# Kernel optimization log

Measured on AMD Instinct MI355X. Metric: run time of the kernel, lower is better.

The kernel has to match this reference:

```python
"""Hybrid diffusion/flow-matching backbone block over latent tokens with a context prefix.

One trunk layer (DEPTH) in the parallel-branch style (Griffin/Hawk-type merge):
  latent sub-layer 1: h = adaLN(RMSNorm(x)); ONE combined projection h @ w_in whose columns
     feed (a) bidirectional multi-scale retention (RetNet, chunkwise-recurrent form, 2-D axial
     rotary on q/k, per-head RMS group norm, swish output gate), (b) chunked gMLP spatial
     gating (u * (W_s LN(v) + b), W_s a full 128x128 position mixer per channel group), and
     (c) one per-channel sigmoid merge gate per branch; each branch is projected to D_MODEL,
     merged by the gates, then ONE output projection; gated residual add.
  latent sub-layer 2: adaLN(RMSNorm(x)) -> SwiGLU FFN; gated residual add.
  final RMSNorm.
Context tokens share the layer weights, are modulated by c_ctx, and only read context; the
retention latent scans start from the final context states of their own direction.

Inputs: x (BATCH, SEQ, D_MODEL), c (BATCH, D_MODEL), ctx (BATCH, CTX_LEN, D_MODEL),
c_ctx (D_MODEL,), per-layer weights stacked on a leading DEPTH axis.
Output: latent stream (BATCH, SEQ, D_MODEL).
"""
import jax, jax.numpy as jnp
from jax import lax

D_MODEL = 2048
BATCH = 8
SEQ = 2048
DEPTH = 1

CTX_LEN = 256
GRID_W = 64
RET_HEADS = 8
RET_DK = 256
RET_DV = 256
RET_QK = RET_HEADS * RET_DK
RET_VW = RET_HEADS * RET_DV
RET_CHUNK = 128
ROPE_FREQS = RET_DK // 4
ROPE_BASE = 10000.0
SG_GROUPS = 8
SG_CHUNK = 128
SG_WIDTH = 2048
SG_GD = SG_WIDTH // SG_GROUPS
FFN_HIDDEN = -(-8 * D_MODEL // (3 * 256)) * 256
EPS = 1e-6
Q_OFF = 0
K_OFF = Q_OFF + RET_QK
V_OFF = K_OFF + RET_QK
G_OFF = V_OFF + RET_VW
U_OFF = G_OFF + RET_VW
VS_OFF = U_OFF + SG_WIDTH
GR_OFF = VS_OFF + SG_WIDTH
GS_OFF = GR_OFF + D_MODEL
D_IN = GS_OFF + D_MODEL


F32 = jnp.float32


def rmsnorm(x, g):
    xf = x.astype(F32)
    y = xf * lax.rsqrt(jnp.mean(xf * xf, axis=-1, keepdims=True) + EPS)
    return (y * g.astype(F32)).astype(x.dtype)


def layernorm(x, g, b):
    xf = x.astype(F32)
    mu = jnp.mean(xf, axis=-1, keepdims=True)
    var = jnp.mean(jnp.square(xf - mu), axis=-1, keepdims=True)
    y = (xf - mu) * lax.rsqrt(var + EPS)
    return (y * g.astype(F32) + b.astype(F32)).astype(x.dtype)


def adaln(cond, w_mod, b_mod):
    return jnp.split(jax.nn.silu(cond) @ w_mod + b_mod, 6, axis=-1)


def modulate(h, shift, scale):
    return h * (1.0 + scale) + shift


def rope_tables(L):
    rows = L // GRID_W
    row = jnp.repeat(jnp.arange(rows), GRID_W)
    col = jnp.tile(jnp.arange(GRID_W), rows)
    freq = ROPE_BASE ** (-jnp.arange(ROPE_FREQS, dtype=F32) / ROPE_FREQS)
    ang = jnp.stack([row, col], axis=-1).astype(F32)[:, :, None] * freq
    return jnp.cos(ang), jnp.sin(ang)


def apply_rope(x, cos, sin):
    B, L, H, Dk = x.shape
    xb = x.reshape(B, L, H, 2, 2, ROPE_FREQS)
    x1, x2 = xb[..., 0, :], xb[..., 1, :]
    c = cos[None, :, None]
    s = sin[None, :, None]
    return jnp.stack([x1 * c - x2 * s, x2 * c + x1 * s], axis=-2).reshape(B, L, H, Dk).astype(x.dtype)


def log_decay(logit):
    return -jax.nn.softplus(-logit.astype(F32))


def retention_scan(q, k, v, lg, s0, include_diag):
    B, H, L, _ = q.shape
    Dv = v.shape[-1]
    C = RET_CHUNK
    n = L // C

    def chunks(t):
        return jnp.moveaxis(t.reshape(B, H, n, C, t.shape[-1]), 2, 0)

    idx = jnp.arange(C, dtype=F32)
    diff = idx[:, None] - idx[None, :]
    mask = (diff >= 0) if include_diag else (diff > 0)
    decay_in = jnp.where(mask, jnp.exp(lg[:, None, None] * jnp.maximum(diff, 0.0)), 0.0)
    q_dec = jnp.exp(lg[:, None] * (idx + 1.0))[None, :, :, None]
    k_dec = jnp.exp(lg[:, None] * (C - 1.0 - idx))[None, :, :, None]
    c_dec = jnp.exp(lg * C)[None, :, None, None]

    def step(S, qkv):
        qc, kc, vc = qkv
        scores = jnp.einsum('bhid,bhjd->bhij', qc, kc) * decay_in
        out = (jnp.einsum('bhij,bhje->bhie', scores, vc)
               + jnp.einsum('bhid,bhde->bhie', qc, S) * q_dec)
        S = S * c_dec + jnp.einsum('bhjd,bhje->bhde', kc * k_dec, vc)
        return S, out

    _, out = lax.scan(step, s0, (chunks(q), chunks(k), chunks(v)))
    return jnp.moveaxis(out, 0, 2).reshape(B, H, L, Dv)


def bidirectional_retention(q, k, v, lg_f, lg_b, s_f, s_b):
    q, k, v = (jnp.swapaxes(t.astype(F32), 1, 2) for t in (q, k, v))
    flip = lambda t: jnp.flip(t, axis=2)
    fwd = retention_scan(q, k, v, lg_f, s_f, True)
    bwd = flip(retention_scan(flip(q), flip(k), flip(v), lg_b, s_b, False))
    return jnp.swapaxes(fwd + bwd, 1, 2)


def context_states(k, v, lg_f, lg_b):
    Lc = k.shape[2]
    j = jnp.arange(Lc, dtype=F32)
    w_f = jnp.exp(lg_f[:, None] * (Lc - 1.0 - j))[None, :, :, None]
    w_b = jnp.exp(lg_b[:, None] * j)[None, :, :, None]
    s_f = jnp.einsum('bhld,bhle->bhde', k * w_f, v)
    s_b = jnp.einsum('bhld,bhle->bhde', k * w_b, v)
    return s_f, s_b


def spatial_gating(u, vs, ln_g, ln_b, w_s, b_s):
    B, L, _ = u.shape
    n = L // SG_CHUNK
    vn = layernorm(vs, ln_g, ln_b).reshape(B, n, SG_CHUNK, SG_GROUPS, SG_GD)
    mixed = jnp.einsum('gij,bnjgd->bnigd', w_s, vn) + b_s.T[None, None, :, :, None]
    return u * mixed.reshape(B, L, SG_WIDTH)


def token_mixer(h, s_f, s_b, rope, w_in, lg_f, lg_b, sg_ln_g, sg_ln_b, sg_w, sg_b,
                w_ret_o, w_sg_o, w_out):
    B, L, _ = h.shape
    p = h @ w_in
    q = p[..., Q_OFF:K_OFF].reshape(B, L, RET_HEADS, RET_DK)
    k = p[..., K_OFF:V_OFF].reshape(B, L, RET_HEADS, RET_DK) * (RET_DK ** -0.5)
    v = p[..., V_OFF:G_OFF].reshape(B, L, RET_HEADS, RET_DV)
    g_ret = p[..., G_OFF:U_OFF]
    u = jax.nn.gelu(p[..., U_OFF:VS_OFF])
    vs = jax.nn.gelu(p[..., VS_OFF:GR_OFF])
    gate_r = jax.nn.sigmoid(p[..., GR_OFF:GS_OFF].astype(F32))
    gate_s = jax.nn.sigmoid(p[..., GS_OFF:D_IN].astype(F32))
    if rope is not None:
        q = apply_rope(q, *rope)
        k = apply_rope(k, *rope)
    ret = bidirectional_retention(q, k, v, lg_f, lg_b, s_f, s_b)
    ret = ret * lax.rsqrt(jnp.mean(ret * ret, axis=-1, keepdims=True) + EPS)
    ret = ret.reshape(B, L, RET_VW) * jax.nn.silu(g_ret)
    y_ret = ret @ w_ret_o
    y_sg = spatial_gating(u, vs, sg_ln_g, sg_ln_b, sg_w, sg_b) @ w_sg_o
    return (gate_r * y_ret + gate_s * y_sg) @ w_out


def swiglu(h, w_ffn_in, w_ffn_out):
    a, b = jnp.split(h @ w_ffn_in, 2, axis=-1)
    return (jax.nn.silu(a) * b) @ w_ffn_out


def setup_inputs(seed: int = 0) -> dict:
    key = jax.random.key(seed)
    ks = jax.random.split(key, 24)
    nrm = lambda k, shape, s: jax.random.normal(k, shape, F32) * s
    base_logit = jnp.log(2.0 ** (5.0 + jnp.arange(RET_HEADS, dtype=F32)) - 1.0)
    return {
        "x": nrm(ks[0], (BATCH, SEQ, D_MODEL), 1.0),
        "c": nrm(ks[1], (BATCH, D_MODEL), 1.0),
        "ctx": nrm(ks[2], (BATCH, CTX_LEN, D_MODEL), 1.0),
        "c_ctx": nrm(ks[3], (D_MODEL,), 1.0),
        "w_mod": nrm(ks[4], (DEPTH, D_MODEL, 6 * D_MODEL), 0.5 * D_MODEL ** -0.5),
        "b_mod": nrm(ks[5], (DEPTH, 6 * D_MODEL), 0.01),
        "norm1_g": 1.0 + nrm(ks[6], (DEPTH, D_MODEL), 0.02),
        "w_in": nrm(ks[7], (DEPTH, D_MODEL, D_IN), D_MODEL ** -0.5),
        "ret_decay_fwd": base_logit[None] + nrm(ks[8], (DEPTH, RET_HEADS), 0.1),
        "ret_decay_bwd": base_logit[None] + nrm(ks[9], (DEPTH, RET_HEADS), 0.1),
        "sg_ln_g": 1.0 + nrm(ks[10], (DEPTH, SG_WIDTH), 0.02),
        "sg_ln_b": nrm(ks[11], (DEPTH, SG_WIDTH), 0.02),
        "sg_w": nrm(ks[12], (DEPTH, SG_GROUPS, SG_CHUNK, SG_CHUNK), 0.5 * SG_CHUNK ** -0.5),
        "sg_b": 1.0 + nrm(ks[13], (DEPTH, SG_GROUPS, SG_CHUNK), 0.02),
        "w_ret_o": nrm(ks[14], (DEPTH, RET_VW, D_MODEL), RET_VW ** -0.5),
        "w_sg_o": nrm(ks[15], (DEPTH, SG_WIDTH, D_MODEL), SG_WIDTH ** -0.5),
        "w_out": nrm(ks[16], (DEPTH, D_MODEL, D_MODEL), D_MODEL ** -0.5),
        "norm2_g": 1.0 + nrm(ks[17], (DEPTH, D_MODEL), 0.02),
        "w_ffn_in": nrm(ks[18], (DEPTH, D_MODEL, 2 * FFN_HIDDEN), D_MODEL ** -0.5),
        "w_ffn_out": nrm(ks[19], (DEPTH, FFN_HIDDEN, D_MODEL), FFN_HIDDEN ** -0.5),
        "final_norm_g": 1.0 + nrm(ks[20], (D_MODEL,), 0.02),
    }


def reference(x, c, ctx, c_ctx, w_mod, b_mod, norm1_g, w_in, ret_decay_fwd, ret_decay_bwd,
              sg_ln_g, sg_ln_b, sg_w, sg_b, w_ret_o, w_sg_o, w_out, norm2_g,
              w_ffn_in, w_ffn_out, final_norm_g):
    B, L, _ = x.shape
    rope = rope_tables(L)
    ctx_s = ctx
    for l in range(DEPTH):
        sh1, sc1, gt1, sh2, sc2, gt2 = (t[:, None, :] for t in adaln(c, w_mod[l], b_mod[l]))
        csh1, csc1, cgt1, csh2, csc2, cgt2 = adaln(c_ctx, w_mod[l], b_mod[l])
        lg_f = log_decay(ret_decay_fwd[l])
        lg_b = log_decay(ret_decay_bwd[l])
        mixer_params = (w_in[l], lg_f, lg_b, sg_ln_g[l], sg_ln_b[l], sg_w[l], sg_b[l],
                        w_ret_o[l], w_sg_o[l], w_out[l])

        hc = modulate(rmsnorm(ctx_s, norm1_g[l]), csh1, csc1)
        Lc = hc.shape[1]
        kc = (hc @ w_in[l][:, K_OFF:V_OFF]).reshape(B, Lc, RET_HEADS, RET_DK) * (RET_DK ** -0.5)
        vc = (hc @ w_in[l][:, V_OFF:G_OFF]).reshape(B, Lc, RET_HEADS, RET_DV)
        s_f, s_b = context_states(jnp.swapaxes(kc.astype(F32), 1, 2),
                                  jnp.swapaxes(vc.astype(F32), 1, 2), lg_f, lg_b)

        h = modulate(rmsnorm(x, norm1_g[l]), sh1, sc1)
        x = x + gt1 * token_mixer(h, s_f, s_b, rope, *mixer_params)
        h2 = modulate(rmsnorm(x, norm2_g[l]), sh2, sc2)
        x = x + gt2 * swiglu(h2, w_ffn_in[l], w_ffn_out[l])

        if l < DEPTH - 1:
            zero = jnp.zeros((B, RET_HEADS, RET_DK, RET_DV), F32)
            ctx_s = ctx_s + cgt1 * token_mixer(hc, zero, zero, None, *mixer_params)
            hc2 = modulate(rmsnorm(ctx_s, norm2_g[l]), csh2, csc2)
            ctx_s = ctx_s + cgt2 * swiglu(hc2, w_ffn_in[l], w_ffn_out[l])
    return rmsnorm(x, final_norm_g)
```

## Files before the change

### kernel.hip

```cpp
#include <hip/hip_runtime.h>
#include <hip/hip_cooperative_groups.h>
#include <cstdio>
#include <cstdint>
namespace cg = cooperative_groups;

#define LAS __attribute__((address_space(3)))
typedef unsigned short bf16_t;
typedef short bf16x8 __attribute__((ext_vector_type(8)));
typedef short s16x4 __attribute__((ext_vector_type(4)));
typedef short v4i16_t __attribute__((ext_vector_type(4)));
typedef float f32x2 __attribute__((ext_vector_type(2)));
typedef float f32x4 __attribute__((ext_vector_type(4)));
typedef float f32x16 __attribute__((ext_vector_type(16)));
typedef unsigned u32x2 __attribute__((ext_vector_type(2)));
typedef unsigned u32x4 __attribute__((ext_vector_type(4)));
typedef __bf16 bf16x2_t __attribute__((ext_vector_type(2)));

constexpr int DM = 2048, NB = 8, SEQ = 2048, MTOK = NB * SEQ, LCTX = 256, MCTX = NB * LCTX, NH = 8, DIN = 16384, FF = 5632, NMOD = 12288;
constexpr float EPS = 1e-6f;
constexpr size_t MiB = 1u << 20;
constexpr size_t WS_MOD = 0, WS_ROPE = 512 * 1024, WS_SGW = 576 * 1024;
constexpr size_t WS_WF1 = 1 * MiB, WS_WF2 = 45 * MiB, WS_W3 = 67 * MiB, WS_Q = 91 * MiB, WS_WIN = 155 * MiB, WS_H = 219 * MiB, WS_K = 291 * MiB, WS_V = 355 * MiB,
                 WS_KC = 419 * MiB, WS_VC = 427 * MiB, WS_G = 435 * MiB, WS_END = 499 * MiB;
constexpr size_t WS_T = WS_WIN, WS_HID = WS_WIN;
constexpr int LDS_BYTES = 153600;
constexpr int LDS_XCH = 131072, LDS_XS = 147456, LDS_STATS = 148480, LDS_BARST = 149504;
constexpr size_t WS_BAR = 896 * 1024;

__device__ __forceinline__ unsigned cvtpk(float lo, float hi) { f32x2 v = {lo, hi}; bf16x2_t b = __builtin_convertvector(v, bf16x2_t); return __builtin_bit_cast(unsigned, b); }
__device__ __forceinline__ float bflo(unsigned w) { return __uint_as_float(w << 16); }
__device__ __forceinline__ float bfhi(unsigned w) { return __uint_as_float(w & 0xffff0000u); }
__device__ __forceinline__ float bf2f(bf16_t b) { return __uint_as_float(((unsigned)b) << 16); }
__device__ __forceinline__ float fast_sigmoid(float x) { return __builtin_amdgcn_rcpf(1.0f + __builtin_amdgcn_exp2f(-1.4426950408889634f * x)); }
__device__ __forceinline__ float fast_silu(float x) { return x * fast_sigmoid(x); }
__device__ __forceinline__ float fast_gelu(float x) { const float z = 0.7978845608028654f * (x + 0.044715f * x * x * x); return x * fast_sigmoid(2.0f * z); }
__device__ __forceinline__ float wave_sum(float v) {
#pragma unroll
    for (int o = 1; o < 64; o <<= 1) v += __shfl_xor(v, o);
    return v;
}

namespace pg8 {
constexpr int BM = 256, BK = 64, HALF = 128, HTB = HALF * BK * 2, STAGE_BYTES = 8 * HTB, NXCD = 8, WGM = 8;
__host__ __device__ __forceinline__ int lds_byte(int r, int c) { const int st = (r >> 4) * 2 + (c >> 5), rr = r & 15, cc = c & 31, ob = rr * 64 + cc * 2; return st * 1024 + (ob ^ (((ob >> 9) & 1) << 5)); }
__host__ __device__ __forceinline__ void stage_rc(int b, int& R, int& C) { const int st = b / 1024, sb = b % 1024, swz = sb ^ (((sb >> 9) & 1) << 5); R = (st >> 1) * 16 + swz / 64; C = (st & 1) * 32 + (swz % 64) / 2; }
__host__ __device__ __forceinline__ int perm32(int rho) { const int n = rho >> 4, i = rho & 15; return 8 * (i >> 2) + 4 * n + (i & 3); }

struct Unit { int pm, pn, which; };
struct Gemm { const bf16_t* A; const bf16_t* Bt; const bf16_t* A2; const bf16_t* Bt2; int K; };

struct Order {
    int nM, nN, pn0, nwg, G, c, nextra, dual;
    __device__ void init(int nM_, int nN_, int pn0_, int nextra_, int G_, int c_, int dual_ = 0) { nM = nM_; nN = nN_; pn0 = pn0_; nwg = nM * nN; nextra = nextra_; G = G_; c = c_; dual = dual_; }
    __device__ bool next(int i, Unit& u) const {
        u.which = dual ? (i & 1) : 0; if (dual) i >>= 1;
        long L = (long)i * G + c;
        if (L < nwg) {
            int wgid = (int)L; { const int q = nwg / NXCD, r = nwg % NXCD, xcd = wgid % NXCD, off = wgid / NXCD; wgid = (xcd < r ? xcd * (q + 1) : r * (q + 1) + (xcd - r) * q) + off; }
            const int nig = WGM * nN, gid = wgid / nig, fm = gid * WGM, gsz = (nM - fm) < WGM ? (nM - fm) : WGM;
            u.pm = fm + ((wgid % nig) % gsz); u.pn = pn0 + (wgid % nig) / gsz; return true;
        }
        L -= nwg;
        if (L < nextra) { u.pm = 64 + (int)(L & 7); u.pn = 8 + (int)(L >> 3); return true; }
        return false;
    }
};

template <class Epi>
__device__ __forceinline__ void gemm_phase(LAS unsigned char* lds, const Gemm g, const Order& S, const Epi& E) {
    int tid_ = threadIdx.x; asm volatile("" : "+v"(tid_));
    const int tid = tid_, wid = __builtin_amdgcn_readfirstlane(tid >> 6), lane = tid & 63, wr = wid >> 2, wc = wid & 3, fr = lane & 15, fq = lane >> 4;
    const int K = g.K, nt = K / BK;
    unsigned voffA[2], voffB[2];
#pragma unroll
    for (int i = 0; i < 2; ++i) { int R, C; stage_rc(tid * 16 + i * 8192, R, C); const int Rb = (R & ~31) + perm32(R & 31);
        voffA[i] = (unsigned)(R * K + C) * 2u; voffB[i] = (unsigned)(Rb * K + C) * 2u; }
// ... 317 lines not shown

template <bool FINAL>
__device__ __forceinline__ void rows_phase(const float* srcL, const float* srcC, int nL, int nTot, const float* g, const float* mod, int sh_off, int sc_off, void* dst, int gw, int NGW, int lane) {
    asm volatile("" : "+v"(lane));
    const int per = (nTot + NGW - 1) / NGW; const int r0 = gw * per; int r1 = r0 + per; if (r1 > nTot) r1 = nTot;
    if (r0 >= r1) return;
    f32x4 v[8], A[8], B[8]; int cur = -1;
    { const float* p = (r0 < nL ? srcL + (size_t)r0 * DM : srcC + (size_t)(r0 - nL) * DM) + lane * 4;
#pragma unroll
      for (int j = 0; j < 8; ++j) v[j] = *(const f32x4*)(p + j * 256); }
#pragma unroll 1
    for (int row = r0; row < r1; ++row) {
        f32x4 vn[8];
        const bool more = row + 1 < r1;
        if (more) { const int rn = row + 1; const float* p = (rn < nL ? srcL + (size_t)rn * DM : srcC + (size_t)(rn - nL) * DM) + lane * 4;
#pragma unroll
            for (int j = 0; j < 8; ++j) vn[j] = *(const f32x4*)(p + j * 256); }
        const int mr = FINAL ? 0 : (row < nL ? (row >> 11) : 8);
        if (mr != cur) { cur = mr;
#pragma unroll
            for (int j = 0; j < 8; ++j) { const int o = j * 256 + lane * 4; const f32x4 gg = *(const f32x4*)(g + o);
                if (FINAL) { A[j] = gg; B[j] = (f32x4){0.f, 0.f, 0.f, 0.f}; }
                else { const float* mp = mod + (size_t)mr * NMOD + o; A[j] = gg * (*(const f32x4*)(mp + sc_off) + 1.0f); B[j] = *(const f32x4*)(mp + sh_off); } } }
        float ss = 0.f;
#pragma unroll
        for (int j = 0; j < 8; ++j) ss += (v[j][0] * v[j][0] + v[j][1] * v[j][1]) + (v[j][2] * v[j][2] + v[j][3] * v[j][3]);
        const float rstd = 1.0f / sqrtf(wave_sum(ss) * (1.0f / DM) + EPS);
#pragma unroll
        for (int j = 0; j < 8; ++j) { const int o = j * 256 + lane * 4;
            if (FINAL) *(f32x4*)((float*)dst + (size_t)row * DM + o) = v[j] * rstd * A[j];
            else { const f32x4 y = v[j] * rstd * A[j] + B[j]; u32x2 w; w.x = cvtpk(y[0], y[1]); w.y = cvtpk(y[2], y[3]); *(u32x2*)((bf16_t*)dst + (size_t)row * DM + o) = w; } }
        if (more) {
#pragma unroll
            for (int j = 0; j < 8; ++j) v[j] = vn[j]; }
    }
}

__device__ __forceinline__ s16x4 vtr(const LAS unsigned char* p) { return __builtin_bit_cast(s16x4, __builtin_amdgcn_ds_read_tr16_b64_v4i16((LAS v4i16_t*)p)); }
#define MFMA32(a, b, c) __builtin_amdgcn_mfma_f32_32x32x16_bf16((a), (b), (c), 0, 0, 0)

__device__ __forceinline__ void glds16(const void* gsrc, unsigned lds_dst) { unsigned keep;
    asm volatile("s_mov_b32 %0, m0\n\ts_mov_b32 m0, %2\n\ts_nop 0\n\tglobal_load_lds_dwordx4 %1, off\n\ts_mov_b32 m0, %0" : "=&s"(keep) : "v"(gsrc), "s"(lds_dst) : "memory"); }
template <bool ISV>
__device__ __forceinline__ void ret_issue(LAS unsigned char* dst, const bf16_t* T, int wid, int lane) {
    const int rsub = lane >> 5, pc = lane & 31;
    const unsigned d0 = (unsigned)(__UINTPTR_TYPE__)dst;
#pragma unroll
    for (int cc = 0; cc < 4; ++cc) {
        const int c = wid * 4 + cc, row = 2 * c + rsub;
        const int lc = ISV ? (pc ^ ((row & 3) << 2)) : (pc ^ (row & 15));
        glds16(T + (size_t)row * DM + lc * 8, (unsigned)__builtin_amdgcn_readfirstlane(d0 + c * 1024));
    }
}
struct RetC { const bf16_t *Kl0, *Vl0, *Kc0, *Vc0; float lf2, lb2, gi, gi8, gb, gb8; int iabs, qr0, r, h, hf, tq, vlane, myx, pbx; };
template <bool PV, bool CTX>
__device__ __forceinline__ void ret_iter(LAS unsigned char* lds, const RetC& c, int kt, f32x16 (&O)[4], const bf16x8 (&qf)[16], int wid, int lane) {
    LAS unsigned char* xch = lds + LDS_XCH;
    asm volatile("s_waitcnt vmcnt(0) lgkmcnt(0)" ::: "memory");
    __builtin_amdgcn_s_barrier();
    asm volatile("" ::: "memory");
    if (kt + 1 < 36) { const int k1 = kt + 1; ret_issue<false>(lds + (k1 & 1) * 65536, k1 < 32 ? c.Kl0 + (size_t)(k1 * 64) * DM : c.Kc0 + (size_t)((k1 - 32) * 64) * DM, wid, lane); }
    if (kt < 36) ret_issue<true>(lds + 32768 + (kt & 1) * 65536, kt < 32 ? c.Vl0 + (size_t)(kt * 64) * DM : c.Vc0 + (size_t)((kt - 32) * 64) * DM, wid, lane);
    const LAS unsigned char* Kl = lds + (kt & 1) * 65536;
    int krow = 32 * c.hf + c.r; asm volatile("" : "+v"(krow));
    const LAS unsigned char* kb = Kl + krow * 512; const int cx = ((krow & 15) ^ c.h) << 4;
    f32x16 st;
#pragma unroll
    for (int i = 0; i < 16; ++i) st[i] = 0.f;
    bf16x8 kf[2][4];
#define RET_PIN asm volatile("" ::: "memory")
#define RET_SB __builtin_amdgcn_sched_barrier(0)
#define RET_KREAD(g) do { _Pragma("unroll") for (int j = 0; j < 4; ++j) kf[(g) & 1][j] = *(const LAS bf16x8*)(kb + ((32 * (4 * (g) + j)) ^ cx)); RET_PIN; } while (0)
#define RET_KMMA(g) do { _Pragma("unroll") for (int j = 0; j < 4; ++j) st = MFMA32(kf[(g) & 1][j], qf[4 * (g) + j], st); } while (0)
    RET_KREAD(0); RET_SB;
    RET_KREAD(1); RET_KMMA(0); RET_SB;
    RET_KREAD(2); RET_KMMA(1); RET_SB;
    RET_KREAD(3); RET_KMMA(2); RET_SB;
    if (PV) {
        const LAS unsigned char* Vl = lds + 32768 + ((kt + 1) & 1) * 65536;
        int vb = c.vlane; asm volatile("" : "+v"(vb));
        const LAS unsigned char* vbase = Vl + vb;
        const LAS unsigned char* pbase = xch + c.pbx;
        const int vo0 = ((0 ^ c.tq) & 3) << 6, vo1 = ((1 ^ c.tq) & 3) << 6, vo2 = ((2 ^ c.tq) & 3) << 6, vo3 = ((3 ^ c.tq) & 3) << 6;
        s16x4 vlo[2][4], vhi[2][4]; bf16x8 pf[2];
#define RET_VREAD(g) do { const LAS unsigned char* _p = vbase + ((g) * 16) * 512; pf[(g) & 1] = *(const LAS bf16x8*)(pbase + (g) * 1024); \
            vlo[(g) & 1][0] = vtr(_p + vo0); vhi[(g) & 1][0] = vtr(_p + vo0 + 4096); vlo[(g) & 1][1] = vtr(_p + vo1); vhi[(g) & 1][1] = vtr(_p + vo1 + 4096); \
            vlo[(g) & 1][2] = vtr(_p + vo2); vhi[(g) & 1][2] = vtr(_p + vo2 + 4096); vlo[(g) & 1][3] = vtr(_p + vo3); vhi[(g) & 1][3] = vtr(_p + vo3 + 4096); RET_PIN; } while (0)
#define RET_VMMA(g) do { _Pragma("unroll") for (int d = 0; d < 4; ++d) O[d] = MFMA32(pf[(g) & 1], __builtin_shufflevector(vlo[(g) & 1][d], vhi[(g) & 1][d], 0, 1, 2, 3, 4, 5, 6, 7), O[d]); } while (0)
        RET_VREAD(0); RET_KMMA(3); RET_SB;
        RET_VREAD(1); RET_VMMA(0); RET_SB;
        RET_VREAD(2); RET_VMMA(1); RET_SB;
        RET_VREAD(3); RET_VMMA(2); RET_SB;
        RET_VMMA(3); RET_SB;
#undef RET_VREAD
#undef RET_VMMA
    } else {
        RET_KMMA(3); RET_SB;
    }
#undef RET_KREAD
#undef RET_KMMA
#undef RET_SB
#undef RET_PIN
    {
        const int k0 = kt * 64 + 32 * c.hf;
        if (!CTX) {
            const int d0 = c.iabs - (k0 + 4 * c.h);
            if (k0 != c.qr0) {
                const bool fwd = c.qr0 > k0;
                const float m = fwd ? c.gi : c.gb, m8 = fwd ? c.gi8 : c.gb8;
                float w[4]; w[0] = __builtin_amdgcn_exp2f((float)d0 * (fwd ? c.lf2 : -c.lb2)); w[1] = w[0] * m; w[2] = w[1] * m; w[3] = w[2] * m;
#pragma unroll
                for (int q4 = 0; q4 < 4; ++q4) {
#pragma unroll
                    for (int e = 0; e < 4; ++e) { st[4 * q4 + e] *= w[e]; w[e] *= m8; } }
            } else {
#pragma unroll
                for (int i = 0; i < 16; ++i) { const int dist = d0 - ((i & 3) + 8 * (i >> 2)); const float fd = (float)dist; st[i] *= __builtin_amdgcn_exp2f(fd * (dist >= 0 ? c.lf2 : -c.lb2)); }
            }
        } else {
            const int l0 = (kt - 32) * 64 + 32 * c.hf + 4 * c.h;
            float wf[4], wb[4];
            wf[0] = __builtin_amdgcn_exp2f(c.lf2 * (float)(c.iabs + LCTX - l0)); wf[1] = wf[0] * c.gi; wf[2] = wf[1] * c.gi; wf[3] = wf[2] * c.gi;
            wb[0] = __builtin_amdgcn_exp2f(c.lb2 * (float)(SEQ + l0 - c.iabs)); wb[1] = wb[0] * c.gb; wb[2] = wb[1] * c.gb; wb[3] = wb[2] * c.gb;
#pragma unroll
            for (int q4 = 0; q4 < 4; ++q4) {
#pragma unroll
                for (int e = 0; e < 4; ++e) { st[4 * q4 + e] *= wf[e] + wb[e]; wf[e] *= c.gi8; wb[e] *= c.gb8; } }
        }
    }
    u32x4 p0, p1;
    p0.x = cvtpk(st[0], st[1]); p0.y = cvtpk(st[2], st[3]); p0.z = cvtpk(st[4], st[5]); p0.w = cvtpk(st[6], st[7]);
    p1.x = cvtpk(st[8], st[9]); p1.y = cvtpk(st[10], st[11]); p1.z = cvtpk(st[12], st[13]); p1.w = cvtpk(st[14], st[15]);
    asm volatile("s_waitcnt lgkmcnt(0)" ::: "memory");
    __builtin_amdgcn_s_barrier();
    asm volatile("" ::: "memory");
    *(LAS u32x4*)(xch + c.myx) = p0; *(LAS u32x4*)(xch + c.myx + 1024) = p1;
}

__device__ __forceinline__ void retention_unit(LAS unsigned char* lds, const Args& a, int b, int hh, int qb, int wid, int lane) {
    unsigned char* ws = a.ws;
    bf16_t* Qp = (bf16_t*)(ws + WS_Q); const bf16_t* Kp = (const bf16_t*)(ws + WS_K); const bf16_t* Vp = (const bf16_t*)(ws + WS_V);
    const bf16_t* KCp = (const bf16_t*)(ws + WS_KC); const bf16_t* VCp = (const bf16_t*)(ws + WS_VC); const bf16_t* Gp = (const bf16_t*)(ws + WS_G);
    asm volatile("" : "+v"(lane));
    const int r = lane & 31, h = lane >> 5, rg = wid >> 1, hf = wid & 1;
    RetC c;
    c.lf2 = -log1pf(expf(-a.dec_f[hh])) * 1.4426950408889634f; c.lb2 = -log1pf(expf(-a.dec_b[hh])) * 1.4426950408889634f;
    c.iabs = qb * 128 + rg * 32 + r; c.qr0 = qb * 128 + rg * 32; c.r = r; c.h = h; c.hf = hf;
    c.gi = exp2f(-c.lf2); { const float t2 = c.gi * c.gi, t4 = t2 * t2; c.gi8 = t4 * t4; } c.gb = exp2f(c.lb2); { const float t2 = c.gb * c.gb, t4 = t2 * t2; c.gb8 = t4 * t4; }
#define RET_UNI(x) x = __uint_as_float(__builtin_amdgcn_readfirstlane(__float_as_uint(x)))
    RET_UNI(c.lf2); RET_UNI(c.lb2); RET_UNI(c.gi); RET_UNI(c.gi8); RET_UNI(c.gb); RET_UNI(c.gb8);
#undef RET_UNI
    bf16x8 qf[16];
    { const bf16_t* qp = Qp + (size_t)(b * SEQ + c.iabs) * DM + hh * 256 + 8 * h;
#pragma unroll
      for (int s = 0; s < 16; ++s) qf[s] = *(const bf16x8*)(qp + 16 * s); }
    f32x16 O[4];
#pragma unroll
    for (int d = 0; d < 4; ++d)
#pragma unroll
        for (int i = 0; i < 16; ++i) O[d][i] = 0.f;
    c.Kl0 = Kp + (size_t)(b * SEQ) * DM + hh * 256; c.Vl0 = Vp + (size_t)(b * SEQ) * DM + hh * 256;
    c.Kc0 = KCp + (size_t)(b * LCTX) * DM + hh * 256; c.Vc0 = VCp + (size_t)(b * LCTX) * DM + hh * 256;
    const int tq = (lane & 15) >> 2, tp = lane & 3, g16 = (lane >> 4) & 1;
    c.tq = tq; c.vlane = (4 * h + tq) * 512 + (2 * g16 + (tp >> 1)) * 16 + (tp & 1) * 8 + hf * 256;
    c.myx = ((wid * 2) * 64 + lane) * 16; c.pbx = (((wid & ~1) * 2) * 64 + lane) * 16;
    ret_issue<false>(lds, c.Kl0, wid, lane);
    ret_iter<false, false>(lds, c, 0, O, qf, wid, lane);
#pragma unroll 1
    for (int kt = 1; kt < 32; ++kt) ret_iter<true, false>(lds, c, kt, O, qf, wid, lane);
#pragma unroll 1
    for (int kt = 32; kt <= 36; ++kt) ret_iter<true, true>(lds, c, kt, O, qf, wid, lane);
    LAS float* xs = (LAS float*)(lds + LDS_XS);
    float rs[16];
#pragma unroll
    for (int i = 0; i < 16; ++i) { float s = 0.f;
#pragma unroll
        for (int d = 0; d < 4; ++d) s += O[d][i] * O[d][i];
        s += __shfl_xor(s, 1); s += __shfl_xor(s, 2); s += __shfl_xor(s, 4); s += __shfl_xor(s, 8); s += __shfl_xor(s, 16);
        rs[i] = s; if (r == 0) xs[wid * 32 + (i & 3) + 8 * (i >> 2) + 4 * h] = s; }
    __syncthreads();
#pragma unroll
    for (int i = 0; i < 16; ++i) { const float s = rs[i] + xs[(wid ^ 1) * 32 + (i & 3) + 8 * (i >> 2) + 4 * h]; rs[i] = 1.0f / sqrtf(s * (1.0f / 256.0f) + EPS); }
    const size_t obase = (size_t)(b * SEQ + qb * 128 + rg * 32 + 4 * h) * DM + hh * 256 + hf * 128 + r;
#pragma unroll
    for (int hh2 = 0; hh2 < 2; ++hh2) {
        bf16_t gv[8][4];
#pragma unroll
        for (int ii = 0; ii < 8; ++ii) { const int i = hh2 * 8 + ii; const size_t off = obase + (size_t)((i & 3) + 8 * (i >> 2)) * DM;
#pragma unroll
            for (int d = 0; d < 4; ++d) gv[ii][d] = Gp[off + 32 * d]; }
        asm volatile("" ::: "memory");
#pragma unroll
        for (int ii = 0; ii < 8; ++ii) { const int i = hh2 * 8 + ii; const size_t off = obase + (size_t)((i & 3) + 8 * (i >> 2)) * DM;
#pragma unroll
            for (int d = 0; d < 4; ++d) Qp[off + 32 * d] = (bf16_t)(cvtpk(O[d][i] * rs[i] * bf2f(gv[ii][d]), 0.f) & 0xffffu); }
        asm volatile("" ::: "memory");
    }
}

__device__ __forceinline__ void spatial_unit(LAS unsigned char* lds, const Args& a, int b, int n, int ghalf, int tid, int wid, int lane) {
    bf16_t* Up = (bf16_t*)a.out; const bf16_t* VSp = (const bf16_t*)a.out + (size_t)MTOK * DM;
    const bf16_t* Wb = (const bf16_t*)(a.ws + WS_SGW);
    asm volatile("" : "+v"(lane)); asm volatile("" : "+v"(tid));
    LAS f32x2* stats = (LAS f32x2*)(lds + LDS_STATS);
    const int tok0 = b * SEQ + n * 128;
#pragma unroll 1
    for (int t0 = wid * 16; t0 < wid * 16 + 16; t0 += 4) {
        u32x4 w[4][4];
#pragma unroll
        for (int tt = 0; tt < 4; ++tt)
#pragma unroll
            for (int j = 0; j < 4; ++j) w[tt][j] = *(const u32x4*)(VSp + (size_t)(tok0 + t0 + tt) * DM + j * 512 + lane * 8);
#pragma unroll
        for (int tt = 0; tt < 4; ++tt) { float s = 0.f, ss = 0.f;
#pragma unroll
            for (int j = 0; j < 4; ++j)
#pragma unroll
                for (int e = 0; e < 4; ++e) { const float x0 = bflo(w[tt][j][e]), x1 = bfhi(w[tt][j][e]); s += x0 + x1; ss += x0 * x0 + x1 * x1; }
            s = wave_sum(s); ss = wave_sum(ss);
            const float mean = s * (1.0f / DM); float var = ss * (1.0f / DM) - mean * mean; var = var > 0.f ? var : 0.f;
            if (lane == 0) stats[t0 + tt] = (f32x2){mean, 1.0f / sqrtf(var + EPS)}; }
    }
    __syncthreads();
    const int r = lane & 31, h = lane >> 5, ib = wid & 3, dbh = wid >> 2;
    const int tq = (lane & 15) >> 2, tp = lane & 3, g16 = (lane >> 4) & 1;
    for (int gi = 0; gi < 4; ++gi) {
        const int g = ghalf * 4 + gi;
        { const int lc = tid & 31, ch = g * 256 + lc * 8, row0 = tid >> 5;
          u32x4 w[8];
#pragma unroll
          for (int it = 0; it < 8; ++it) w[it] = *(const u32x4*)(VSp + (size_t)(tok0 + row0 + it * 16) * DM + ch);
          const f32x4 g0 = *(const f32x4*)(a.sg_ln_g + ch), g1 = *(const f32x4*)(a.sg_ln_g + ch + 4), b0 = *(const f32x4*)(a.sg_ln_b + ch), b1 = *(const f32x4*)(a.sg_ln_b + ch + 4);
#pragma unroll
          for (int it = 0; it < 8; ++it) { const int row = row0 + it * 16; const f32x2 st = stats[row];
            u32x4 o;
            o.x = cvtpk((bflo(w[it].x) - st.x) * st.y * g0[0] + b0[0], (bfhi(w[it].x) - st.x) * st.y * g0[1] + b0[1]);
            o.y = cvtpk((bflo(w[it].y) - st.x) * st.y * g0[2] + b0[2], (bfhi(w[it].y) - st.x) * st.y * g0[3] + b0[3]);
            o.z = cvtpk((bflo(w[it].z) - st.x) * st.y * g1[0] + b1[0], (bfhi(w[it].z) - st.x) * st.y * g1[1] + b1[1]);
            o.w = cvtpk((bflo(w[it].w) - st.x) * st.y * g1[2] + b1[2], (bfhi(w[it].w) - st.x) * st.y * g1[3] + b1[3]);
            *(LAS u32x4*)(lds + row * 512 + ((lc ^ ((row & 3) << 2)) << 4)) = o; } }
        __syncthreads();
        f32x16 acc[4];
#pragma unroll
        for (int d = 0; d < 4; ++d)
#pragma unroll
            for (int i = 0; i < 16; ++i) acc[d][i] = 0.f;
        const bf16_t* wrow = Wb + (size_t)g * 16384 + (size_t)(ib * 32 + r) * 128 + 8 * h;
        bf16x8 afr[8];
#pragma unroll
        for (int ks = 0; ks < 8; ++ks) afr[ks] = *(const bf16x8*)(wrow + 16 * ks);
// ... 67 lines not shown
        unsigned* bar = b.bar;
        __builtin_amdgcn_s_waitcnt(0);
        unsigned nloc = b.st[0], nx = b.st[1];
        if (nloc == 0u) { xcd_barrier_complete(bar, b.x, nloc, nx); b.st[0] = nloc; b.st[1] = nx; }
        const unsigned old = xb_add(&bar[XB_XSUB(b.x)], 1u);
        const unsigned gen = old / nloc;
        if (old + 1u == (gen + 1u) * nloc) {
            __builtin_amdgcn_fence(__ATOMIC_RELEASE, "agent");
            asm volatile("s_waitcnt vmcnt(0)" ::: "memory");
            const unsigned og = xb_add(&bar[XB_TOP], 1u);
            const unsigned tg = og / nx;
            if (og + 1u == (tg + 1u) * nx) xb_add(&bar[XB_TOPGEN], 1u);
            else XB_SPIN(xb_ld(&bar[XB_TOPGEN]) == tg, bar);
            __builtin_amdgcn_fence(__ATOMIC_ACQUIRE, "agent");
            xb_add(&bar[XB_XGEN(b.x)], 1u);
            asm volatile("s_waitcnt vmcnt(0)" ::: "memory");
        } else {
            XB_SPIN(xb_ld(&bar[XB_XGEN(b.x)]) == gen, bar);
            __builtin_amdgcn_fence(__ATOMIC_ACQUIRE, "agent");
            asm volatile("s_waitcnt vmcnt(0)" ::: "memory");
        }
    }
    __syncthreads();
}

__global__ void __launch_bounds__(512, 2) fwd_megakernel(Args a) {
    extern __shared__ __attribute__((aligned(16))) unsigned char lds_raw[];
    LAS unsigned char* lds = (LAS unsigned char*)lds_raw;
    cg::grid_group grid = cg::this_grid();
    const int tid = threadIdx.x, wid = __builtin_amdgcn_readfirstlane(tid >> 6), lane = tid & 63;
    const int G = gridDim.x, bx = blockIdx.x;
    unsigned char* ws = a.ws;
    const float* MOD = (const float*)(ws + WS_MOD);
    const int gw = bx * 8 + wid, NGW = G * 8;

    if (tid < 4) ((LAS unsigned*)(lds + LDS_BARST))[tid] = 0u;
    __syncthreads();
    const XcdBarrier xbar = xcd_barrier_post((unsigned*)(ws + WS_BAR), (volatile LAS unsigned*)(lds + LDS_BARST));
#define GRID_BAR() xcd_barrier(xbar)
    if (a.dec_f[0] < -1e30f) grid.sync();
    p0_prologue(a, lds, tid, wid, lane, G);
    GRID_BAR();
    rows_phase<false>(a.x, a.ctx, MTOK, MTOK + MCTX, a.norm1_g, MOD, 0, DM, (void*)(ws + WS_H), gw, NGW, lane);
    GRID_BAR();
    {
        EpiIn E{(bf16_t*)(ws + WS_Q), (bf16_t*)(ws + WS_K), (bf16_t*)(ws + WS_V), (bf16_t*)(ws + WS_G), (bf16_t*)a.out, (bf16_t*)a.out + (size_t)MTOK * DM,
                (bf16_t*)(ws + WS_KC), (bf16_t*)(ws + WS_VC), (const f32x4*)(ws + WS_ROPE)};
        pg8::Gemm g{(const bf16_t*)(ws + WS_H), (const bf16_t*)(ws + WS_WIN), nullptr, nullptr, DM}; pg8::Order S; S.init(64, 48, 0, 128, G, bx);
        pg8::gemm_phase(lds, g, S, E);
        if (G == 256) { if (bx >= 128) convert_ffn(a, lds, (bx - 128) * 8 + wid, 128 * 8, wid, lane); }
        else convert_ffn(a, lds, gw, NGW, wid, lane);
    }
    GRID_BAR();
    for (int i = 0; ; ++i) {
        int b, hh, qb;
        if (G == 256) { if (i >= 4) break; const int xcd = bx & 7, j = i * 32 + (bx >> 3); hh = xcd; b = j >> 4; qb = j & 15; }
        else { const int idx = i * G + bx; if (idx >= 1024) break; b = idx >> 7; hh = (idx >> 4) & 7; qb = idx & 15; }
        retention_unit(lds, a, b, hh, qb, wid, lane);
        __syncthreads();
    }
    for (int idx = bx; idx < 256; idx += G) { spatial_unit(lds, a, idx >> 5, (idx >> 1) & 15, idx & 1, tid, wid, lane); }
    GRID_BAR();
    {
        EpiIn E{(bf16_t*)(ws + WS_Q), (bf16_t*)(ws + WS_K), (bf16_t*)(ws + WS_V), (bf16_t*)(ws + WS_G), (bf16_t*)a.out, (bf16_t*)a.out + (size_t)MTOK * DM,
                (bf16_t*)(ws + WS_KC), (bf16_t*)(ws + WS_VC), (const f32x4*)(ws + WS_ROPE)};
        pg8::Gemm g{(const bf16_t*)(ws + WS_H), (const bf16_t*)(ws + WS_WIN), nullptr, nullptr, DM}; pg8::Order S; S.init(64, 16, 48, 0, G, bx);
        pg8::gemm_phase(lds, g, S, E);
    }
    GRID_BAR();
    {
        EpiDual E{(const bf16_t*)(ws + WS_K), (const bf16_t*)(ws + WS_V), (bf16_t*)(ws + WS_G)};
        pg8::Gemm g{(const bf16_t*)(ws + WS_Q), (const bf16_t*)(ws + WS_W3), (const bf16_t*)a.out, (const bf16_t*)(ws + WS_W3 + 8 * MiB), DM}; pg8::Order S; S.init(64, 8, 0, 0, G, bx, 1);
        pg8::gemm_phase(lds, g, S, E);
    }
    GRID_BAR();
    {
        EpiRes E{a.x, MOD + 2 * DM, a.out};
        pg8::Gemm g{(const bf16_t*)(ws + WS_G), (const bf16_t*)(ws + WS_W3 + 16 * MiB), nullptr, nullptr, DM}; pg8::Order S; S.init(64, 8, 0, 0, G, bx);
        pg8::gemm_phase(lds, g, S, E);
    }
    GRID_BAR();
    rows_phase<false>(a.out, a.out, MTOK, MTOK, a.norm2_g, MOD, 3 * DM, 4 * DM, (void*)(ws + WS_Q), gw, NGW, lane);
    GRID_BAR();
    {
        EpiSwiglu E{(bf16_t*)(ws + WS_HID)};
        pg8::Gemm g{(const bf16_t*)(ws + WS_Q), (const bf16_t*)(ws + WS_WF1), nullptr, nullptr, DM}; pg8::Order S; S.init(64, 44, 0, 0, G, bx);
        pg8::gemm_phase(lds, g, S, E);
    }
    GRID_BAR();
    {
        EpiRes E{a.out, MOD + 5 * DM, a.out};
        pg8::Gemm g{(const bf16_t*)(ws + WS_HID), (const bf16_t*)(ws + WS_WF2), nullptr, nullptr, FF}; pg8::Order S; S.init(64, 8, 0, 0, G, bx);
        pg8::gemm_phase(lds, g, S, E);
    }
    GRID_BAR();
    rows_phase<true>(a.out, a.out, MTOK, MTOK, a.final_g, MOD, 0, 0, (void*)a.out, gw, NGW, lane);
}

extern "C" void kernel_launch(void* const* d_in, const int* in_sizes, int n_in, void* d_out, int out_size, void* d_ws, size_t ws_size, hipStream_t stream) {
    static int grid_blocks = 0;
    if (grid_blocks == 0) {
        if (n_in != 21 || out_size != MTOK * DM || ws_size < WS_END) { fprintf(stderr, "kernel_launch: unexpected problem (n_in %d, out %d, ws %zu)\n", n_in, out_size, ws_size); grid_blocks = -1; return; }
        int dev = 0, cus = 0, per_cu = 0;
        hipGetDevice(&dev);
        hipDeviceGetAttribute(&cus, hipDeviceAttributeMultiprocessorCount, dev);
        if (hipFuncSetAttribute((const void*)fwd_megakernel, hipFuncAttributeMaxDynamicSharedMemorySize, LDS_BYTES) != hipSuccess) { fprintf(stderr, "kernel_launch: hipFuncSetAttribute failed\n"); grid_blocks = -1; return; }
        if (hipOccupancyMaxActiveBlocksPerMultiprocessor(&per_cu, (const void*)fwd_megakernel, 512, LDS_BYTES) != hipSuccess || per_cu < 1) { fprintf(stderr, "kernel_launch: occupancy query gave %d\n", per_cu); per_cu = 1; }
        (void)hipGetLastError();
        grid_blocks = cus * (per_cu > 1 ? 1 : per_cu);
        if (grid_blocks < 1) grid_blocks = 256;
    }
    if (grid_blocks < 0) return;
    if (hipMemsetAsync((char*)d_ws + WS_BAR, 0, XCD_BAR_WORDS * 4, stream) != hipSuccess) { fprintf(stderr, "kernel_launch: memset of the barrier words failed\n"); return; }
    Args a{};
// ... 8 lines not shown
```

Before: 2.961 ms.

## Split retention into half-sequence chunks with precomputed decayed cross-chunk states

Each retention query block now scans only the 1024 keys of its own half-sequence instead of all 2048 latent keys plus the context. The contribution of the other half and of the context is folded into decayed KV state matrices. A new state_unit phase computes these states (context-only and context-plus-half, per direction) with MFMA, and the query side applies them as a state-times-query product. Spatial gating moves into the same phase as the state build, which adds a grid barrier and a 32 MiB workspace region. The rounding of states to bf16 may change numerics.

```diff
diff --git a/kernel.hip b/kernel.hip
--- a/kernel.hip
+++ b/kernel.hip
@@ -21,7 +21,7 @@
 constexpr size_t MiB = 1u << 20;
 constexpr size_t WS_MOD = 0, WS_ROPE = 512 * 1024, WS_SGW = 576 * 1024;
 constexpr size_t WS_WF1 = 1 * MiB, WS_WF2 = 45 * MiB, WS_W3 = 67 * MiB, WS_Q = 91 * MiB, WS_WIN = 155 * MiB, WS_H = 219 * MiB, WS_K = 291 * MiB, WS_V = 355 * MiB,
-                 WS_KC = 419 * MiB, WS_VC = 427 * MiB, WS_G = 435 * MiB, WS_END = 499 * MiB;
+                 WS_KC = 419 * MiB, WS_VC = 427 * MiB, WS_G = 435 * MiB, WS_ST = 499 * MiB, WS_END = 531 * MiB;
 constexpr size_t WS_T = WS_WIN, WS_HID = WS_WIN;
 constexpr int LDS_BYTES = 153600;
 constexpr int LDS_XCH = 131072, LDS_XS = 147456, LDS_STATS = 148480, LDS_BARST = 149504;
@@ -445,15 +445,15 @@
         glds16(T + (size_t)row * DM + lc * 8, (unsigned)__builtin_amdgcn_readfirstlane(d0 + c * 1024));
     }
 }
-struct RetC { const bf16_t *Kl0, *Vl0, *Kc0, *Vc0; float lf2, lb2, gi, gi8, gb, gb8; int iabs, qr0, r, h, hf, tq, vlane, myx, pbx; };
+struct RetC { const bf16_t *Kl0, *Vl0; float lf2, lb2, gi, gi8, gb, gb8; int iabs, qr0, r, h, hf, tq, vlane, myx, pbx, kend; };
 template <bool PV, bool CTX>
 __device__ __forceinline__ void ret_iter(LAS unsigned char* lds, const RetC& c, int kt, f32x16 (&O)[4], const bf16x8 (&qf)[16], int wid, int lane) {
     LAS unsigned char* xch = lds + LDS_XCH;
     asm volatile("s_waitcnt vmcnt(0) lgkmcnt(0)" ::: "memory");
     __builtin_amdgcn_s_barrier();
     asm volatile("" ::: "memory");
-    if (kt + 1 < 36) { const int k1 = kt + 1; ret_issue<false>(lds + (k1 & 1) * 65536, k1 < 32 ? c.Kl0 + (size_t)(k1 * 64) * DM : c.Kc0 + (size_t)((k1 - 32) * 64) * DM, wid, lane); }
-    if (kt < 36) ret_issue<true>(lds + 32768 + (kt & 1) * 65536, kt < 32 ? c.Vl0 + (size_t)(kt * 64) * DM : c.Vc0 + (size_t)((kt - 32) * 64) * DM, wid, lane);
+    if (kt + 1 < c.kend) { const int k1 = kt + 1; ret_issue<false>(lds + (k1 & 1) * 65536, c.Kl0 + (size_t)(k1 * 64) * DM, wid, lane); }
+    if (kt < c.kend) ret_issue<true>(lds + 32768 + (kt & 1) * 65536, c.Vl0 + (size_t)(kt * 64) * DM, wid, lane);
     const LAS unsigned char* Kl = lds + (kt & 1) * 65536;
     int krow = 32 * c.hf + c.r; asm volatile("" : "+v"(krow));
     const LAS unsigned char* kb = Kl + krow * 512; const int cx = ((krow & 15) ^ c.h) << 4;
@@ -533,10 +533,11 @@
 __device__ __forceinline__ void retention_unit(LAS unsigned char* lds, const Args& a, int b, int hh, int qb, int wid, int lane) {
     unsigned char* ws = a.ws;
     bf16_t* Qp = (bf16_t*)(ws + WS_Q); const bf16_t* Kp = (const bf16_t*)(ws + WS_K); const bf16_t* Vp = (const bf16_t*)(ws + WS_V);
-    const bf16_t* KCp = (const bf16_t*)(ws + WS_KC); const bf16_t* VCp = (const bf16_t*)(ws + WS_VC); const bf16_t* Gp = (const bf16_t*)(ws + WS_G);
+    const bf16_t* Gp = (const bf16_t*)(ws + WS_G);
     asm volatile("" : "+v"(lane));
     const int r = lane & 31, h = lane >> 5, rg = wid >> 1, hf = wid & 1;
-    RetC c;
+    const int ch = qb >> 3, kbeg = 16 * ch;
+    RetC c; c.kend = kbeg + 16;
     c.lf2 = -log1pf(expf(-a.dec_f[hh])) * 1.4426950408889634f; c.lb2 = -log1pf(expf(-a.dec_b[hh])) * 1.4426950408889634f;
     c.iabs = qb * 128 + rg * 32 + r; c.qr0 = qb * 128 + rg * 32; c.r = r; c.h = h; c.hf = hf;
     c.gi = exp2f(-c.lf2); { const float t2 = c.gi * c.gi, t4 = t2 * t2; c.gi8 = t4 * t4; } c.gb = exp2f(c.lb2); { const float t2 = c.gb * c.gb, t4 = t2 * t2; c.gb8 = t4 * t4; }
@@ -553,16 +554,44 @@
 #pragma unroll
         for (int i = 0; i < 16; ++i) O[d][i] = 0.f;
     c.Kl0 = Kp + (size_t)(b * SEQ) * DM + hh * 256; c.Vl0 = Vp + (size_t)(b * SEQ) * DM + hh * 256;
-    c.Kc0 = KCp + (size_t)(b * LCTX) * DM + hh * 256; c.Vc0 = VCp + (size_t)(b * LCTX) * DM + hh * 256;
     const int tq = (lane & 15) >> 2, tp = lane & 3, g16 = (lane >> 4) & 1;
     c.tq = tq; c.vlane = (4 * h + tq) * 512 + (2 * g16 + (tp >> 1)) * 16 + (tp & 1) * 8 + hf * 256;
     c.myx = ((wid * 2) * 64 + lane) * 16; c.pbx = (((wid & ~1) * 2) * 64 + lane) * 16;
-    ret_issue<false>(lds, c.Kl0, wid, lane);
-    ret_iter<false, false>(lds, c, 0, O, qf, wid, lane);
+    ret_issue<false>(lds, c.Kl0 + (size_t)(kbeg * 64) * DM, wid, lane);
+    ret_iter<false, false>(lds, c, kbeg, O, qf, wid, lane);
 #pragma unroll 1
-    for (int kt = 1; kt < 32; ++kt) ret_iter<true, false>(lds, c, kt, O, qf, wid, lane);
+    for (int kt = kbeg + 1; kt <= kbeg + 16; ++kt) ret_iter<true, false>(lds, c, kt, O, qf, wid, lane);
+    {
+        const bf16_t* ST = (const bf16_t*)(ws + WS_ST) + (size_t)((b * 8 + hh) * 4) * 65536;
+        const int g16 = (lane >> 4) & 1, tp = lane & 3, tq = c.tq;
+        const unsigned l0 = (unsigned)(__UINTPTR_TYPE__)lds;
 #pragma unroll 1
-    for (int kt = 32; kt <= 36; ++kt) ret_iter<true, true>(lds, c, kt, O, qf, wid, lane);
+        for (int dir = 0; dir < 2; ++dir) {
+            __syncthreads();
+            const bf16_t* S = ST + (size_t)(dir * 2 + ch) * 65536;
+            { const int row0 = 32 * wid + (lane >> 5), pc = lane & 31;
+              const bf16_t* sp = S + (size_t)row0 * 256; unsigned ld = l0 + wid * 16384;
+#pragma unroll 1
+              for (int cc = 0; cc < 16; ++cc) { const int lc = pc ^ (((2 * cc + (lane >> 5)) & 3) << 2);
+                  glds16(sp + lc * 8, (unsigned)__builtin_amdgcn_readfirstlane(ld)); sp += 512; ld += 1024; } }
+            asm volatile("s_waitcnt vmcnt(0)" ::: "memory");
+            __syncthreads();
+            const float aq = __builtin_amdgcn_exp2f(dir == 0 ? c.lf2 * (float)(c.iabs - 1024 * ch + 1) : c.lb2 * (float)(1024 * (ch + 1) - c.iabs));
+#pragma unroll
+            for (int s = 0; s < 16; ++s) {
+                const u32x4 qw = __builtin_bit_cast(u32x4, qf[s]); u32x4 pw;
+                pw.x = cvtpk(bflo(qw.x) * aq, bfhi(qw.x) * aq); pw.y = cvtpk(bflo(qw.y) * aq, bfhi(qw.y) * aq);
+                pw.z = cvtpk(bflo(qw.z) * aq, bfhi(qw.z) * aq); pw.w = cvtpk(bflo(qw.w) * aq, bfhi(qw.w) * aq);
+                const bf16x8 af = __builtin_bit_cast(bf16x8, pw);
+                const LAS unsigned char* vb = lds + (16 * s + 8 * h + tq) * 512 + (2 * g16 + (tp >> 1)) * 16 + (tp & 1) * 8;
+#pragma unroll
+                for (int d = 0; d < 4; ++d) { const int blk = 4 * hf + d;
+                    const LAS unsigned char* vp = vb + (((blk ^ tq) & 3) << 6) + (blk >> 2) * 256;
+                    const s16x4 lo = vtr(vp), hi = vtr(vp + 4 * 512);
+                    O[d] = MFMA32(af, __builtin_shufflevector(lo, hi, 0, 1, 2, 3, 4, 5, 6, 7), O[d]); }
+            }
+        }
+    }
     LAS float* xs = (LAS float*)(lds + LDS_XS);
     float rs[16];
 #pragma unroll
@@ -589,6 +618,67 @@
             for (int d = 0; d < 4; ++d) Qp[off + 32 * d] = (bf16_t)(cvtpk(O[d][i] * rs[i] * bf2f(gv[ii][d]), 0.f) & 0xffffu); }
         asm volatile("" ::: "memory");
     }
+}
+
+__device__ __forceinline__ void state_unit(LAS unsigned char* lds, const Args& a, int b, int hh, int dir, int eh, int wid, int lane) {
+    unsigned char* ws = a.ws;
+    asm volatile("" : "+v"(lane));
+    const int r = lane & 31, h = lane >> 5, tq = (lane & 15) >> 2, tp = lane & 3, g16 = (lane >> 4) & 1;
+    float lg2 = -log1pf(expf(-(dir ? a.dec_b[hh] : a.dec_f[hh]))) * 1.4426950408889634f;
+    lg2 = __uint_as_float(__builtin_amdgcn_readfirstlane(__float_as_uint(lg2)));
+    const float m = exp2f(dir ? lg2 : -lg2);
+    const float g1024 = exp2f(1024.0f * lg2);
+    const bf16_t* Kc = (const bf16_t*)(ws + WS_KC) + (size_t)(b * LCTX) * DM + hh * 256; const bf16_t* Vc = (const bf16_t*)(ws + WS_VC) + (size_t)(b * LCTX) * DM + hh * 256;
+    const bf16_t* Kl = (const bf16_t*)(ws + WS_K) + (size_t)(b * SEQ + dir * 1024) * DM + hh * 256; const bf16_t* Vl = (const bf16_t*)(ws + WS_V) + (size_t)(b * SEQ + dir * 1024) * DM + hh * 256;
+    bf16_t* ST = (bf16_t*)(ws + WS_ST) + (size_t)((b * 8 + hh) * 4) * 65536;
+    f32x16 acc[4];
+#pragma unroll
+    for (int d = 0; d < 4; ++d)
+#pragma unroll
+        for (int i = 0; i < 16; ++i) acc[d][i] = 0.f;
+    const int lanec = (2 * g16 + (tp >> 1)) * 16 + (tp & 1) * 8;
+    ret_issue<true>(lds, Kc, wid, lane); ret_issue<true>(lds + 32768, Vc, wid, lane);
+#pragma unroll 1
+    for (int t = 0; t < 20; ++t) {
+        asm volatile("s_waitcnt vmcnt(0) lgkmcnt(0)" ::: "memory");
+        __builtin_amdgcn_s_barrier();
+        asm volatile("" ::: "memory");
+        if (t + 1 < 20) { const int t1 = t + 1; const bf16_t* kp = t1 < 4 ? Kc + (size_t)(t1 * 64) * DM : Kl + (size_t)((t1 - 4) * 64) * DM; const bf16_t* vp = t1 < 4 ? Vc + (size_t)(t1 * 64) * DM : Vl + (size_t)((t1 - 4) * 64) * DM;
+            ret_issue<true>(lds + (t1 & 1) * 65536, kp, wid, lane); ret_issue<true>(lds + (t1 & 1) * 65536 + 32768, vp, wid, lane); }
+        if (t == 4) {
+            bf16_t* S = ST + (size_t)(dir ? 3 : 0) * 65536;
+#pragma unroll
+            for (int d = 0; d < 4; ++d)
+#pragma unroll
+                for (int i = 0; i < 16; ++i) { S[(size_t)(32 * wid + (i & 3) + 8 * (i >> 2) + 4 * h) * 256 + 128 * eh + 32 * d + r] = (bf16_t)(cvtpk(acc[d][i], 0.f) & 0xffffu); acc[d][i] *= g1024; }
+        }
+        const LAS unsigned char* Kt = lds + (t & 1) * 65536; const LAS unsigned char* Vt = Kt + 32768;
+        const int p0 = (t < 4 ? 64 * t : 64 * (t - 4)) + 8 * h, last = t < 4 ? 255 : 1023;
+#pragma unroll
+        for (int s = 0; s < 4; ++s) {
+            const LAS unsigned char* kb = Kt + (16 * s + 8 * h + tq) * 512 + lanec + (((wid ^ tq) & 3) << 6) + (wid >> 2) * 256;
+            const s16x4 klo = vtr(kb), khi = vtr(kb + 4 * 512);
+            const int p = p0 + 16 * s;
+            float w = __builtin_amdgcn_exp2f(lg2 * (float)(dir ? p : last - p));
+            const u32x2 lw = __builtin_bit_cast(u32x2, klo), hw = __builtin_bit_cast(u32x2, khi);
+            float kv[8] = {bflo(lw.x), bfhi(lw.x), bflo(lw.y), bfhi(lw.y), bflo(hw.x), bfhi(hw.x), bflo(hw.y), bfhi(hw.y)};
+#pragma unroll
+            for (int j = 0; j < 8; ++j) { kv[j] *= w; w *= m; }
+            u32x4 pw; pw.x = cvtpk(kv[0], kv[1]); pw.y = cvtpk(kv[2], kv[3]); pw.z = cvtpk(kv[4], kv[5]); pw.w = cvtpk(kv[6], kv[7]);
+            const bf16x8 af = __builtin_bit_cast(bf16x8, pw);
+            const LAS unsigned char* vb = Vt + (16 * s + 8 * h + tq) * 512 + lanec;
+#pragma unroll
+            for (int d = 0; d < 4; ++d) { const int blk = 4 * eh + d;
+                const LAS unsigned char* vp = vb + (((blk ^ tq) & 3) << 6) + (blk >> 2) * 256;
+                const s16x4 lo = vtr(vp), hi = vtr(vp + 4 * 512);
+                acc[d] = MFMA32(af, __builtin_shufflevector(lo, hi, 0, 1, 2, 3, 4, 5, 6, 7), acc[d]); }
+        }
+    }
+    { bf16_t* S = ST + (size_t)(dir ? 2 : 1) * 65536;
+#pragma unroll
+      for (int d = 0; d < 4; ++d)
+#pragma unroll
+          for (int i = 0; i < 16; ++i) S[(size_t)(32 * wid + (i & 3) + 8 * (i >> 2) + 4 * h) * 256 + 128 * eh + 32 * d + r] = (bf16_t)(cvtpk(acc[d][i], 0.f) & 0xffffu); }
 }
 
 __device__ __forceinline__ void spatial_unit(LAS unsigned char* lds, const Args& a, int b, int n, int ghalf, int tid, int wid, int lane) {
@@ -762,6 +852,9 @@
         else convert_ffn(a, lds, gw, NGW, wid, lane);
     }
     GRID_BAR();
+    for (int idx = bx; idx < 256; idx += G) { state_unit(lds, a, idx >> 5, (idx >> 2) & 7, (idx >> 1) & 1, idx & 1, wid, lane); __syncthreads(); }
+    for (int idx = bx; idx < 256; idx += G) { spatial_unit(lds, a, idx >> 5, (idx >> 1) & 15, idx & 1, tid, wid, lane); }
+    GRID_BAR();
     for (int i = 0; ; ++i) {
         int b, hh, qb;
         if (G == 256) { if (i >= 4) break; const int xcd = bx & 7, j = i * 32 + (bx >> 3); hh = xcd; b = j >> 4; qb = j & 15; }
@@ -769,7 +862,6 @@
         retention_unit(lds, a, b, hh, qb, wid, lane);
         __syncthreads();
     }
-    for (int idx = bx; idx < 256; idx += G) { spatial_unit(lds, a, idx >> 5, (idx >> 1) & 15, idx & 1, tid, wid, lane); }
     GRID_BAR();
     {
         EpiIn E{(bf16_t*)(ws + WS_Q), (bf16_t*)(ws + WS_K), (bf16_t*)(ws + WS_V), (bf16_t*)(ws + WS_G), (bf16_t*)a.out, (bf16_t*)a.out + (size_t)MTOK * DM,
```

After: 2.903 ms. -2.0%, faster.
